# Optimization experiments

Measured on AMD Instinct MI355X. Metric: run time of the kernel, lower is better.

Reference implementation:

```python
"""Hybrid decoder block with parallel head groups (Hymba-style integration).

One layer:
  h   = RMSNorm(x)
  P   = h @ W_in        single combined projection, columns partitioned among
                        the stick-breaking group (q, k, v) and the GLA group
                        (q, k, v, low-rank gate stage 1, output gate)
  o_A = stick-breaking attention over 8 heads (head dim 64), strictly causal
  o_B = chunked gated linear attention over 4 heads (dk 64, dv 128)
  each group output is RMS-normalised per head (GLA additionally swish-gated),
  concatenated over head groups -> W_out -> residual add
  h   = RMSNorm(x); ConvFFN: up-proj -> causal depthwise conv (width 3)
        -> SiLU-gated product -> down-proj -> residual add
  final RMSNorm.
Inputs: x (BATCH, SEQ, D_MODEL) float32 plus per-layer stacked weights.
Output: (BATCH, SEQ, D_MODEL).
"""
import jax, jax.numpy as jnp
from jax import lax
import numpy as np

D_MODEL = 1024
BATCH = 32
SEQ = 2048
DEPTH = 1

SB_HEAD_DIM = 64
SB_WIDTH = D_MODEL // 2
SB_HEADS = SB_WIDTH // SB_HEAD_DIM
GLA_HEADS = 4
GLA_WIDTH = D_MODEL - SB_WIDTH
GLA_DV = GLA_WIDTH // GLA_HEADS
GLA_DK = GLA_DV // 2
GLA_KEY_WIDTH = GLA_HEADS * GLA_DK
GLA_GATE_RANK = 16
GLA_GATE_NORMALIZER = 16.0
GLA_CHUNK = 64
Q_BLOCK = 128
D_FF = 2816
CONV_WIDTH = 3
EPS = 1e-6

IN_SPLITS = (SB_WIDTH, SB_WIDTH, SB_WIDTH,
             GLA_KEY_WIDTH, GLA_KEY_WIDTH, GLA_WIDTH,
             GLA_GATE_RANK, GLA_WIDTH)
IN_COLS = sum(IN_SPLITS)


def rms_norm(x, g):
    xf = x.astype(jnp.float32)
    y = xf * lax.rsqrt(jnp.mean(xf * xf, axis=-1, keepdims=True) + EPS)
    return (y * g.astype(jnp.float32)).astype(x.dtype)


def head_rms_norm(o, g):
    B, H, S, d = o.shape
    of = o.astype(jnp.float32)
    of = of * lax.rsqrt(jnp.mean(of * of, axis=-1, keepdims=True) + EPS)
    of = jnp.transpose(of, (0, 2, 1, 3)).reshape(B, S, H * d)
    return (of * g.astype(jnp.float32)).astype(o.dtype)


def to_heads(t, n_heads):
    B, S, W = t.shape
    return jnp.transpose(t.reshape(B, S, n_heads, W // n_heads), (0, 2, 1, 3))


def stick_breaking_attention(q, k, v):
    """q, k, v: (B, H, S, d). A[t,s] = beta_ts * prod_{s<j<t}(1 - beta_tj), s < t."""
    B, H, S, d = q.shape
    scale = d ** -0.5
    outs = []
    for i in range(S // Q_BLOCK):
        q0 = i * Q_BLOCK
        kn = q0 + Q_BLOCK
        z = jnp.einsum('bhqd,bhkd->bhqk', q[:, :, q0:kn], k[:, :, :kn]).astype(jnp.float32) * scale
        t_idx = q0 + jnp.arange(Q_BLOCK)[:, None]
        s_idx = jnp.arange(kn)[None, :]
        strict = s_idx < t_idx
        log1m = jnp.where(strict, -jax.nn.softplus(z), 0.0)
        after = lax.cumsum(log1m, axis=3, reverse=True) - log1m
        w = jnp.where(strict, jnp.exp(jax.nn.log_sigmoid(z) + after), 0.0)
        outs.append(jnp.einsum('bhqk,bhkd->bhqd', w.astype(v.dtype), v[:, :, :kn]))
    return jnp.concatenate(outs, axis=2)


def gla_chunked(q, k, v, log_a):
    """q, k, log_a: (B, H, S, dk); v: (B, H, S, dv).
    S_t = diag(a_t) S_{t-1} + k_t^T v_t ; o_t = q_t S_t (inclusive of t)."""
    B, H, S, dk = q.shape
    dv = v.shape[-1]
    C = GLA_CHUNK
    N = S // C
    f32 = jnp.float32
    qf = q.astype(f32).reshape(B, H, N, C, dk) * (dk ** -0.5)
    kf = k.astype(f32).reshape(B, H, N, C, dk)
    vf = v.astype(f32).reshape(B, H, N, C, dv)
    b = jnp.cumsum(log_a.astype(f32).reshape(B, H, N, C, dk), axis=3)
    b_last = b[:, :, :, -1:, :]
    q_dec = qf * jnp.exp(b)
    k_inv = kf * jnp.exp(-b)
    k_end = kf * jnp.exp(b_last - b)
    causal = jnp.tril(jnp.ones((C, C), dtype=f32))
    attn = jnp.einsum('bhnik,bhnjk->bhnij', q_dec, k_inv) * causal
    o_intra = jnp.einsum('bhnij,bhnjv->bhniv', attn, vf)
    chunk_kv = jnp.einsum('bhnck,bhncv->bhnkv', k_end, vf)
    decay = jnp.exp(b_last[:, :, :, 0, :])

    def step(state, inp):
        kv_n, dec_n = inp
        return dec_n[..., None] * state + kv_n, state

    init = jnp.zeros((B, H, dk, dv), dtype=f32)
    _, prev = lax.scan(step, init, (jnp.moveaxis(chunk_kv, 2, 0), jnp.moveaxis(decay, 2, 0)))
    prev = jnp.moveaxis(prev, 0, 2)
    o_inter = jnp.einsum('bhnck,bhnkv->bhncv', q_dec, prev)
    return (o_intra + o_inter).reshape(B, H, S, dv).astype(v.dtype)


def causal_depthwise_conv(u, w, bias):
    S = u.shape[1]
    up = jnp.pad(u, ((0, 0), (CONV_WIDTH - 1, 0), (0, 0)))
    out = bias
    for tap in range(CONV_WIDTH):
        out = out + w[tap] * up[:, tap:tap + S]
    return out


def setup_inputs(seed: int = 0) -> dict:
    key = jax.random.key(seed)
    ks = jax.random.split(key, 16)
    nrm = lambda k, shape, s: jax.random.normal(k, shape, dtype=jnp.float32) * s
    gain = lambda k, shape: 1.0 + 0.02 * jax.random.normal(k, shape, dtype=jnp.float32)
    return {
        "x": nrm(ks[0], (BATCH, SEQ, D_MODEL), 1.0),
        "attn_norm_g": gain(ks[1], (DEPTH, D_MODEL)),
        "w_in": nrm(ks[2], (DEPTH, D_MODEL, IN_COLS), D_MODEL ** -0.5),
        "w_gate_up": nrm(ks[3], (DEPTH, GLA_GATE_RANK, GLA_KEY_WIDTH), GLA_GATE_RANK ** -0.5),
        "b_gate_up": nrm(ks[4], (DEPTH, GLA_KEY_WIDTH), 0.1),
        "sb_out_g": gain(ks[5], (DEPTH, SB_WIDTH)),
        "gla_out_g": gain(ks[6], (DEPTH, GLA_WIDTH)),
        "w_out": nrm(ks[7], (DEPTH, D_MODEL, D_MODEL), D_MODEL ** -0.5),
        "ffn_norm_g": gain(ks[8], (DEPTH, D_MODEL)),
        "w_ffn_up": nrm(ks[9], (DEPTH, D_MODEL, 2 * D_FF), D_MODEL ** -0.5),
        "conv_w": nrm(ks[10], (DEPTH, CONV_WIDTH, 2 * D_FF), CONV_WIDTH ** -0.5),
        "conv_b": nrm(ks[11], (DEPTH, 2 * D_FF), 0.01),
        "w_ffn_down": nrm(ks[12], (DEPTH, D_FF, D_MODEL), D_FF ** -0.5),
        "final_norm_g": gain(ks[13], (D_MODEL,)),
    }


def reference(x, attn_norm_g, w_in, w_gate_up, b_gate_up, sb_out_g, gla_out_g, w_out,
              ffn_norm_g, w_ffn_up, conv_w, conv_b, w_ffn_down, final_norm_g):
    offsets = list(np.cumsum(IN_SPLITS)[:-1])
    for l in range(DEPTH):
        h = rms_norm(x, attn_norm_g[l])
        proj = h @ w_in[l]
        sb_q, sb_k, sb_v, g_q, g_k, g_v, g_lr, g_og = jnp.split(proj, offsets, axis=-1)

        o_sb = stick_breaking_attention(to_heads(sb_q, SB_HEADS), to_heads(sb_k, SB_HEADS),
                                        to_heads(sb_v, SB_HEADS))
        o_sb = head_rms_norm(o_sb, sb_out_g[l])

        log_a = jax.nn.log_sigmoid((g_lr @ w_gate_up[l] + b_gate_up[l]).astype(jnp.float32)) / GLA_GATE_NORMALIZER
        o_gla = gla_chunked(to_heads(g_q, GLA_HEADS), to_heads(g_k, GLA_HEADS),
                            to_heads(g_v, GLA_HEADS), to_heads(log_a, GLA_HEADS))
        o_gla = head_rms_norm(o_gla, gla_out_g[l]) * jax.nn.silu(g_og)

        x = x + jnp.concatenate([o_sb, o_gla], axis=-1) @ w_out[l]

        h = rms_norm(x, ffn_norm_g[l])
        u = causal_depthwise_conv(h @ w_ffn_up[l], conv_w[l], conv_b[l])
        a, val = jnp.split(u, 2, axis=-1)
        x = x + (jax.nn.silu(a) * val) @ w_ffn_down[l]
    return rms_norm(x, final_norm_g)
```

## Files before the change

kernel.hip:

```cpp
#include <hip/hip_runtime.h>
#include <hip/hip_cooperative_groups.h>
#include <cstdio>
#include <cstdint>
namespace cg = cooperative_groups;

#define DI __device__ __forceinline__
#define LAS __attribute__((address_space(3)))
typedef unsigned short bf16_t;
typedef short bf16x8 __attribute__((ext_vector_type(8)));
typedef short s16x4 __attribute__((ext_vector_type(4)));
typedef float f32x4 __attribute__((ext_vector_type(4)));
typedef float f32x2 __attribute__((ext_vector_type(2)));
typedef float f32x16 __attribute__((ext_vector_type(16)));
typedef unsigned u32x4 __attribute__((ext_vector_type(4)));
typedef unsigned u32x2 __attribute__((ext_vector_type(2)));
typedef __bf16 bf16x2_t __attribute__((ext_vector_type(2)));

constexpr int T = 65536, SEQ = 2048, NB = 32, D = 1024;
constexpr int PP = 3072;
constexpr int Q_OFF = 0, K_OFF = 512, V_OFF = 1024, GQ_OFF = 1536, GK_OFF = 1792, GV_OFF = 2048, OG_OFF = 2560;
constexpr int N1 = 3328;
constexpr int DFF = 2816, NU = 5632;
constexpr float EPS = 1e-6f;
constexpr float LOG2E = 1.4426950408889634f;
constexpr float QSCALE = 0.125f * LOG2E;

constexpr size_t MiB = 1u << 20;
constexpr size_t WS_CTL = 0;
constexpr size_t WS_SSQ2 = 256 * 1024, WS_SSQ3 = 512 * 1024, WS_RSTD1 = 768 * 1024;
constexpr size_t WS_WIN = 2 * MiB, WS_WOUT = 9 * MiB, WS_WUP = 11 * MiB, WS_WDN = 22 * MiB;
constexpr size_t WS_HHEAD = 28 * MiB, WS_HTAIL = 39 * MiB;
constexpr size_t WS_XB = 64 * MiB;
constexpr size_t WS_PROJ = 192 * MiB;
constexpr size_t WS_B2 = 576 * MiB;
constexpr size_t WS_OCAT = 640 * MiB;
constexpr size_t WS_G = 192 * MiB;
constexpr size_t WS_END = 768 * MiB;

constexpr int GEMM_LDS = 131072;
constexpr int HALO_OFF = GEMM_LDS;
constexpr int MISC_OFF = HALO_OFF + 10240;
constexpr int LDS_BYTES = 147456;

DI unsigned cvt_pk_bf16(float lo, float hi) { f32x2 v = {lo, hi}; bf16x2_t b = __builtin_convertvector(v, bf16x2_t); return __builtin_bit_cast(unsigned, b); }
DI float bf2f(unsigned short v) { return __uint_as_float(((unsigned)v) << 16); }
DI float bflo(unsigned w) { return __uint_as_float(w << 16); }
DI float bfhi(unsigned w) { return __uint_as_float(w & 0xffff0000u); }
DI float fexp2(float x) { return __builtin_amdgcn_exp2f(x); }
DI float flog2(float x) { return __builtin_amdgcn_logf(x); }
DI float wave_sum(float v) {
#pragma unroll
    for (int o = 1; o < 64; o <<= 1) v += __shfl_xor(v, o);
    return v;
}
template <int CTRL, bool BC> DI float dppf(float old, float src) {
    return __int_as_float(__builtin_amdgcn_update_dpp(__float_as_int(old), __float_as_int(src), CTRL, 0xf, 0xf, BC));
}

namespace pg8 {
constexpr int BM = 256, BK = 64, HALF = 128, HTB = HALF * BK * 2, STAGE_BYTES = 8 * HTB, NXCD = 8, WGM = 8;
DI int lds_byte(int r, int c) { const int st = (r >> 4) * 2 + (c >> 5), rr = r & 15, cc = c & 31, ob = rr * 64 + cc * 2; return st * 1024 + (ob ^ (((ob >> 9) & 1) << 5)); }
DI void stage_rc(int b, int& R, int& C) { const int st = b / 1024, sb = b % 1024, swz = sb ^ (((sb >> 9) & 1) << 5); R = (st >> 1) * 16 + swz / 64; C = (st & 1) * 32 + (swz % 64) / 2; }
DI int perm32(int rho) { const int n = rho >> 4, i = rho & 15; return 8 * (i >> 2) + 4 * n + (i & 3); }
struct Unit { int pm, pn; };
struct Gemm { const bf16_t* A; const bf16_t* Bt; int M, N, K; };
struct StaticOrder {
    int nM, nN, nwg, G, c;
    DI void init(int M, int N, int G_, int c_) { nM = M / BM; nN = N / BM; nwg = nM * nN; G = G_; c = c_; }
    DI bool next(int i, Unit& u) const {
        const long L = (long)i * G + c; if (L >= nwg) return false;
        int wgid = (int)L; { const int q = nwg / NXCD, r = nwg % NXCD, xcd = wgid % NXCD, off = wgid / NXCD; wgid = (xcd < r ? xcd * (q + 1) : r * (q + 1) + (xcd - r) * q) + off; }
        const int nig = WGM * nN, gid = wgid / nig, fm = gid * WGM, gsz = (nM - fm) < WGM ? (nM - fm) : WGM;
        u.pm = fm + ((wgid % nig) % gsz); u.pn = (wgid % nig) / gsz; return true;
    }
};

template <class Epi, class Sched, bool ALIGN_EPI = true, bool SP2 = true>
DI void gemm_phase(LAS unsigned char* lds, const Gemm g, const Sched& S, const Epi& E) {
    const int tid = threadIdx.x, wid = __builtin_amdgcn_readfirstlane(tid >> 6), lane = tid & 63, wr = wid >> 2, wc = wid & 3, fr = lane & 15, fq = lane >> 4;
    const int K = g.K, nt = K / BK;
    unsigned voffA[2], voffB[2];
#pragma unroll
    for (int i = 0; i < 2; ++i) { int R, C; stage_rc(tid * 16 + i * 8192, R, C); const int Rb = Epi::PERM ? ((R & ~31) + perm32(R & 31)) : R;
        voffA[i] = (unsigned)(R * K + C) * 2u; voffB[i] = (unsigned)(Rb * K + C) * 2u; }
    const size_t kstep = (size_t)(BK * 2);
    const size_t hstep = (size_t)HALF * K * 2;
    const size_t tstep = 2 * hstep;
    const unsigned ldsw = (unsigned)wid * 1024u;
    const int aoff = lds_byte(wr * 64 + fr, fq * 8), boff = lds_byte(wc * 32 + fr, fq * 8);
#define PG8_SA(b, h) (((b) * 2 + (h)) * HTB)
#define PG8_SB(b, h) ((4 + (b) * 2 + (h)) * HTB)
#define PG8_STAGE(bufoff, gbase, voff) do { _Pragma("unroll") for (int _i = 0; _i < 2; ++_i) \
        __builtin_amdgcn_global_load_lds((const unsigned*)((const char*)(gbase) + (voff)[_i]), (LAS unsigned*)(lds + (bufoff) + ldsw + _i * 8192), 16, 0, 0); } while (0)
#define PG8_LDA(dst, b, h) do { _Pragma("unroll") for (int m = 0; m < 4; ++m) _Pragma("unroll") for (int k = 0; k < 2; ++k) dst[m][k] = *(const LAS bf16x8*)(lds + PG8_SA(b, h) + aoff + m * 2048 + k * 1024); } while (0)
#define PG8_LDB(dst, b, h) do { _Pragma("unroll") for (int n = 0; n < 2; ++n) _Pragma("unroll") for (int k = 0; k < 2; ++k) dst[n][k] = *(const LAS bf16x8*)(lds + PG8_SB(b, h) + boff + n * 2048 + k * 1024); } while (0)
#define PG8_MMA(ai, bj, At, Bt) do { __builtin_amdgcn_s_setprio(1); _Pragma("unroll") for (int m = 0; m < 4; ++m) _Pragma("unroll") for (int n = 0; n < 2; ++n) _Pragma("unroll") for (int k = 0; k < 2; ++k) \
        acc[ai][bj][m][n] = __builtin_amdgcn_mfma_f32_16x16x32_bf16(Bt[n][k], At[m][k], acc[ai][bj][m][n], 0, 0, 0); __builtin_amdgcn_s_setprio(0); } while (0)
#define PG8_WAIT_V(n) asm volatile("s_waitcnt vmcnt(" #n ")" ::: "memory")
#define PG8_WAIT_L(n) asm volatile("s_waitcnt lgkmcnt(" #n ")" ::: "memory")
#define PG8_BAR __builtin_amdgcn_s_barrier()
#define PG8_SCHED __builtin_amdgcn_sched_barrier(0)
    Unit cur, nxt; int ui = 0;
    if (!S.next(0, cur)) return;
    f32x4 acc[2][2][4][2];
#pragma unroll
    for (int a = 0; a < 2; ++a)
#pragma unroll
        for (int b = 0; b < 2; ++b)
#pragma unroll
            for (int m = 0; m < 4; ++m)
#pragma unroll
                for (int n = 0; n < 2; ++n) acc[a][b][m][n] = (f32x4){0.f, 0.f, 0.f, 0.f};
// ... 207 lines not shown
            const f32x4 wa0 = *(const f32x4*)(convw + ch + 4 * n), wa1 = *(const f32x4*)(convw + NU + ch + 4 * n), wa2 = *(const f32x4*)(convw + 2 * NU + ch + 4 * n), ba = *(const f32x4*)(convb + ch + 4 * n);
            const f32x4 wv0 = *(const f32x4*)(convw + DFF + ch + 4 * n), wv1 = *(const f32x4*)(convw + NU + DFF + ch + 4 * n), wv2 = *(const f32x4*)(convw + 2 * NU + DFF + ch + 4 * n), bv = *(const f32x4*)(convb + DFF + ch + 4 * n);
#pragma unroll
            for (int ai = 0; ai < 2; ++ai) {
                asm volatile("" ::: "memory"); __builtin_amdgcn_sched_barrier(0);
                f32x4 pa = {0.f, 0.f, 0.f, 0.f}, pv = {0.f, 0.f, 0.f, 0.f};
                if (fr >= 14) { const LAS float* hp = halo + ((2 * ai + wr) * 2 + (fr - 14)) * 256 + cl + 4 * n; pa = *(const LAS f32x4*)hp; pv = *(const LAS f32x4*)(hp + 128); }
#pragma unroll
                for (int m = 0; m < 4; ++m) {
                    asm volatile("" : "+v"(acc[ai][0][m][n]), "+v"(acc[ai][1][m][n]), "+v"(pa), "+v"(pv));
                    const f32x4 ca = acc[ai][0][m][n], cv = acc[ai][1][m][n];
                    const f32x4 a1 = rot_prev(ca, pa, fr, 1), a2 = rot_prev(ca, pa, fr, 2);
                    const f32x4 v1 = rot_prev(cv, pv, fr, 1), v2 = rot_prev(cv, pv, fr, 2);
                    const f32x4 a = ba + wa0 * a2 + wa1 * a1 + wa2 * ca;
                    const f32x4 v = bv + wv0 * v2 + wv1 * v1 + wv2 * cv;
                    f32x4 o;
#pragma unroll
                    for (int c = 0; c < 4; ++c) o[c] = a[c] * v[c] * __builtin_amdgcn_rcpf(1.f + fexp2(-a[c] * LOG2E));
                    acc[ai][0][m][n] = o; pa = ca; pv = cv;
                    asm volatile("" : "+v"(acc[ai][0][m][n]));
                }
            }
        }
#pragma unroll
        for (int ai = 0; ai < 2; ++ai)
#pragma unroll
            for (int m = 0; m < 4; ++m) { const f32x4 v0 = acc[ai][0][m][0], v1 = acc[ai][0][m][1];
                u32x4 w; w.x = cvt_pk_bf16(v0[0], v0[1]); w.y = cvt_pk_bf16(v0[2], v0[3]); w.z = cvt_pk_bf16(v1[0], v1[1]); w.w = cvt_pk_bf16(v1[2], v1[3]);
                *(u32x4*)(g + (size_t)(row0 + ai * 128 + m * 16) * DFF + ch) = w; }
    }
};

struct Args {
    const float* x; const float* attn_g; const float* w_in; const float* w_gate_up; const float* b_gate_up; const float* sb_g; const float* gla_g; const float* w_out;
    const float* ffn_g; const float* w_up; const float* conv_w; const float* conv_b; const float* w_down; const float* final_g;
    float* out; unsigned char* ws; int ph_lo, ph_hi, coop, pad;
};

DI void tr_item(const float* src, int ldsrc, const float* gain, float cscale, bf16_t* dst, int lddst, LAS float* scr, int lane) {
#pragma unroll 8
    for (int i = 0; i < 32; ++i) { const int kk = 2 * i + (lane >> 5); float v = src[(size_t)kk * ldsrc + (lane & 31)] * cscale; if (gain) v *= gain[kk]; scr[kk * 33 + (lane & 31)] = v; }
    asm volatile("s_waitcnt lgkmcnt(0)" ::: "memory");
    const int c = lane & 7;
#pragma unroll
    for (int j = 0; j < 4; ++j) { const int n = (lane >> 3) + 8 * j; const LAS float* s = scr + (8 * c) * 33 + n;
        u32x4 o; o.x = cvt_pk_bf16(s[0 * 33], s[1 * 33]); o.y = cvt_pk_bf16(s[2 * 33], s[3 * 33]); o.z = cvt_pk_bf16(s[4 * 33], s[5 * 33]); o.w = cvt_pk_bf16(s[6 * 33], s[7 * 33]);
        *(u32x4*)(dst + (size_t)n * lddst + 8 * c) = o; }
    asm volatile("s_waitcnt lgkmcnt(0)" ::: "memory");
}
DI void phase_prep(const Args& a, LAS unsigned char* lds) {
    const int tid = threadIdx.x, lane = tid & 63, wave = tid >> 6;
    const int gw = blockIdx.x * 8 + wave, NGW = gridDim.x * 8;
    LAS float* scr = (LAS float*)(lds + wave * 16384);
    bf16_t* Win = (bf16_t*)(a.ws + WS_WIN); bf16_t* Wout = (bf16_t*)(a.ws + WS_WOUT); bf16_t* Wup = (bf16_t*)(a.ws + WS_WUP); bf16_t* Wdn = (bf16_t*)(a.ws + WS_WDN);
    constexpr int I_IN = 16 * 96, I_OUT = 16 * 32, I_UP = 16 * 176, I_DN = 44 * 32, NIT = I_IN + I_OUT + I_UP + I_DN;
    for (int it = gw; it < NIT; it += NGW) {
        int r = it;
        if (r < I_IN) { const int kb = r / 96, nb = r % 96, k0 = 64 * kb, n0 = 32 * nb, c0 = n0 < 2560 ? n0 : n0 + 16;
            tr_item(a.w_in + (size_t)k0 * 3088 + c0, 3088, a.attn_g + k0, n0 < 512 ? QSCALE : 1.0f, Win + (size_t)n0 * D + k0, D, scr, lane); continue; }
        r -= I_IN;
        if (r < I_OUT) { const int kb = r / 32, nb = r % 32, k0 = 64 * kb, n0 = 32 * nb;
            tr_item(a.w_out + (size_t)k0 * D + n0, D, nullptr, 1.0f, Wout + (size_t)n0 * D + k0, D, scr, lane); continue; }
        r -= I_OUT;
        if (r < I_UP) { const int kb = r / 176, nb = r % 176, k0 = 64 * kb, n0 = 32 * nb, j = n0 >> 8, w = n0 & 255, c0 = w < 128 ? 128 * j + w : DFF + 128 * j + (w - 128);
            tr_item(a.w_up + (size_t)k0 * NU + c0, NU, a.ffn_g + k0, 1.0f, Wup + (size_t)n0 * D + k0, D, scr, lane); continue; }
        r -= I_UP;
        { const int kb = r / 32, nb = r % 32, k0 = 64 * kb, n0 = 32 * nb;
            tr_item(a.w_down + (size_t)k0 * D + n0, D, nullptr, 1.0f, Wdn + (size_t)n0 * DFF + k0, DFF, scr, lane); }
    }
    for (int it = blockIdx.x * 512 + tid; it < 256 * 128; it += gridDim.x * 512) {
        const int n = it >> 7, k0 = (it & 127) * 8;
        float wg[16];
#pragma unroll
        for (int r = 0; r < 16; ++r) wg[r] = a.w_gate_up[r * 256 + n];
        float o[8];
#pragma unroll
        for (int kk = 0; kk < 8; ++kk) { const float* wr_ = a.w_in + (size_t)(k0 + kk) * 3088 + 2560; float s = 0.f;
#pragma unroll
            for (int r4 = 0; r4 < 4; ++r4) { const f32x4 w4 = *(const f32x4*)(wr_ + 4 * r4); s += w4[0] * wg[4 * r4] + w4[1] * wg[4 * r4 + 1] + w4[2] * wg[4 * r4 + 2] + w4[3] * wg[4 * r4 + 3]; }
            o[kk] = s * a.attn_g[k0 + kk]; }
        u32x4 w; w.x = cvt_pk_bf16(o[0], o[1]); w.y = cvt_pk_bf16(o[2], o[3]); w.z = cvt_pk_bf16(o[4], o[5]); w.w = cvt_pk_bf16(o[6], o[7]);
        *(u32x4*)(Win + (size_t)(3072 + n) * D + k0) = w;
    }
    bf16_t* xb = (bf16_t*)(a.ws + WS_XB); float* rstd1 = (float*)(a.ws + WS_RSTD1);
    for (int m = gw; m < T; m += NGW) {
        const f32x4* xr = (const f32x4*)(a.x + (size_t)m * D) + lane; f32x4 v[4]; float s = 0.f;
#pragma unroll
        for (int j = 0; j < 4; ++j) { v[j] = xr[64 * j]; s += (v[j][0] * v[j][0] + v[j][1] * v[j][1]) + (v[j][2] * v[j][2] + v[j][3] * v[j][3]); }
        s = wave_sum(s);
        if (lane == 0) rstd1[m] = 1.0f / sqrtf(s * (1.0f / D) + EPS);
        u32x2* o8 = (u32x2*)(xb + (size_t)m * D) + lane;
#pragma unroll
        for (int j = 0; j < 4; ++j) { u32x2 w; w.x = cvt_pk_bf16(v[j][0], v[j][1]); w.y = cvt_pk_bf16(v[j][2], v[j][3]); o8[64 * j] = w; }
    }
}

#ifndef USE_TR
#define USE_TR 1
#endif
DI s16x4 gather4(const LAS unsigned char* base, int pitchB, int row0, int cbase, int lane) {
#if USE_TR
    const int i = lane & 15;
    const LAS unsigned char* p = base + (row0 + (i >> 2)) * pitchB + (cbase + 4 * (i & 3)) * 2;
    return __builtin_amdgcn_ds_read_tr16_b64_v4i16((LAS s16x4*)p);
#else
    const LAS unsigned char* p = base + row0 * pitchB + (cbase + (lane & 15)) * 2;
    s16x4 r;
    r[0] = *(const LAS short*)(p); r[1] = *(const LAS short*)(p + pitchB); r[2] = *(const LAS short*)(p + 2 * pitchB); r[3] = *(const LAS short*)(p + 3 * pitchB);
    return r;
#endif
}
DI bf16x8 cat8(s16x4 lo, s16x4 hi) { return __builtin_shufflevector(lo, hi, 0, 1, 2, 3, 4, 5, 6, 7); }
DI bf16x8 pack8(float a0, float a1, float a2, float a3, float a4, float a5, float a6, float a7) {
    u32x4 w; w.x = cvt_pk_bf16(a0, a1); w.y = cvt_pk_bf16(a2, a3); w.z = cvt_pk_bf16(a4, a5); w.w = cvt_pk_bf16(a6, a7); return __builtin_bit_cast(bf16x8, w);
}

constexpr int VPITCH = 144;
DI void sb_wave(const bf16_t* proj, bf16_t* ocat, const float* sbg, int b, int h, int q0, LAS unsigned char* vl, int lane) {
    const int r32 = lane & 31, h2 = lane >> 5;
    const size_t rowbase = (size_t)b * SEQ;
    bf16x8 qf[4];
    { const bf16_t* qp = proj + (rowbase + q0 + r32) * PP + Q_OFF + h * 64 + 8 * h2;
#pragma unroll
      for (int s = 0; s < 4; ++s) qf[s] = *(const bf16x8*)(qp + 16 * s); }
    f32x16 o0, o1;
#pragma unroll
    for (int r = 0; r < 16; ++r) { o0[r] = 0.f; o1[r] = 0.f; }
    float carry = 0.f;
    const int grp = (lane >> 4) & 1;
    for (int kt = q0 >> 5; kt >= 0; --kt) {
        const int k0 = kt * 32; const bool diag = (k0 == q0);
        bf16x8 kf[4];
        { const bf16_t* kp = proj + (rowbase + k0 + r32) * PP + K_OFF + h * 64 + 8 * h2;
#pragma unroll
          for (int s = 0; s < 4; ++s) kf[s] = *(const bf16x8*)(kp + 16 * s); }
        { const bf16_t* vp = proj + (rowbase + k0 + (lane >> 1)) * PP + V_OFF + h * 64 + 32 * (lane & 1);
          u32x4 v0 = *(const u32x4*)(vp), v1 = *(const u32x4*)(vp + 8), v2 = *(const u32x4*)(vp + 16), v3 = *(const u32x4*)(vp + 24);
          LAS unsigned char* dp = vl + (lane >> 1) * VPITCH + 64 * (lane & 1);
          *(LAS u32x4*)(dp) = v0; *(LAS u32x4*)(dp + 16) = v1; *(LAS u32x4*)(dp + 32) = v2; *(LAS u32x4*)(dp + 48) = v3; }
        f32x16 z;
#pragma unroll
        for (int r = 0; r < 16; ++r) z[r] = 0.f;
#pragma unroll
        for (int s = 0; s < 4; ++s) z = __builtin_amdgcn_mfma_f32_32x32x16_bf16(kf[s], qf[s], z, 0, 0, 0);
        float L[16];
#pragma unroll
        for (int r = 0; r < 16; ++r) {
            const float zz = z[r];
            float l = -(fmaxf(zz, 0.f) + flog2(1.f + fexp2(-fabsf(zz))));
            if (diag) { const int kvl = (r & 3) + 8 * (r >> 2) + 4 * h2; if (kvl >= r32) l = 0.f; }
            L[r] = l;
        }
        float sg[4], ps[4];
#pragma unroll
        for (int gi = 0; gi < 4; ++gi) { sg[gi] = (L[4 * gi] + L[4 * gi + 1]) + (L[4 * gi + 2] + L[4 * gi + 3]); ps[gi] = __shfl_xor(sg[gi], 32); }
        float e[4]; float run = 0.f;
#pragma unroll
        for (int gi = 3; gi >= 0; --gi) {
            const float hi = h2 ? sg[gi] : ps[gi], lo = h2 ? ps[gi] : sg[gi];
            const float e_hi = run; run += hi; const float e_lo = run; run += lo;
            e[gi] = h2 ? e_hi : e_lo;
        }
        float w[16];
#pragma unroll
        for (int gi = 0; gi < 4; ++gi) {
            float A = carry + e[gi];
#pragma unroll
            for (int j = 3; j >= 0; --j) {
                const int r = 4 * gi + j;
                float wv = fexp2(z[r] + L[r] + A);
                if (diag) { const int kvl = j + 8 * gi + 4 * h2; if (kvl >= r32) wv = 0.f; }
                w[r] = wv; A += L[r];
            }
        }
        carry += run;
        asm volatile("s_waitcnt lgkmcnt(0)" ::: "memory");
#pragma unroll
        for (int s = 0; s < 2; ++s) {
            const bf16x8 pf = pack8(w[8 * s], w[8 * s + 1], w[8 * s + 2], w[8 * s + 3], w[8 * s + 4], w[8 * s + 5], w[8 * s + 6], w[8 * s + 7]);
            const bf16x8 va = cat8(gather4(vl, VPITCH, 16 * s + 4 * h2, 16 * grp, lane), gather4(vl, VPITCH, 16 * s + 8 + 4 * h2, 16 * grp, lane));
            const bf16x8 vb = cat8(gather4(vl, VPITCH, 16 * s + 4 * h2, 32 + 16 * grp, lane), gather4(vl, VPITCH, 16 * s + 8 + 4 * h2, 32 + 16 * grp, lane));
            o0 = __builtin_amdgcn_mfma_f32_32x32x16_bf16(va, pf, o0, 0, 0, 0);
            o1 = __builtin_amdgcn_mfma_f32_32x32x16_bf16(vb, pf, o1, 0, 0, 0);
        }
        asm volatile("s_waitcnt lgkmcnt(0)" ::: "memory");
        if (__all(carry < -160.f)) break;
    }
    float ss = 0.f;
#pragma unroll
    for (int r = 0; r < 16; ++r) ss += o0[r] * o0[r] + o1[r] * o1[r];
    ss += __shfl_xor(ss, 32);
    const float rs = 1.0f / sqrtf(ss * (1.0f / 64.0f) + EPS);
    bf16_t* op = ocat + (rowbase + q0 + r32) * D + h * 64;
#pragma unroll
    for (int dt = 0; dt < 2; ++dt)
#pragma unroll
        for (int gi = 0; gi < 4; ++gi) {
            const int d = 32 * dt + 8 * gi + 4 * h2; const f32x4 gg = *(const f32x4*)(sbg + h * 64 + d);
            const f32x16& o = dt ? o1 : o0;
            u32x2 wv; wv.x = cvt_pk_bf16(o[4 * gi] * rs * gg[0], o[4 * gi + 1] * rs * gg[1]); wv.y = cvt_pk_bf16(o[4 * gi + 2] * rs * gg[2], o[4 * gi + 3] * rs * gg[3]);
            *(u32x2*)(op + d) = wv;
        }
}

constexpr int GP = 144, GVP = 272;
constexpr int G_QD = 0, G_KI = 64 * GP, G_KE = 2 * 64 * GP, G_V = 3 * 64 * GP, G_DEC = G_V + 64 * GVP, G_SSQ = G_DEC + 256, G_END = G_SSQ + 8 * 64 * 4;
DI void gla_unit(const Args& a, int b, int h, LAS unsigned char* lds) {
    const int tid = threadIdx.x, lane = tid & 63, w = tid >> 6, c = lane & 15, g = lane >> 4;
    const bf16_t* proj = (const bf16_t*)(a.ws + WS_PROJ); const float* b2 = (const float*)(a.ws + WS_B2); bf16_t* ocat = (bf16_t*)(a.ws + WS_OCAT);
    const size_t rowbase = (size_t)b * SEQ;
    f32x4 S[4];
#pragma unroll
    for (int dt = 0; dt < 4; ++dt) S[dt] = (f32x4){0.f, 0.f, 0.f, 0.f};
    const int si = tid >> 3, sc8 = (tid & 7) * 8, sv16 = (tid & 7) * 16;
    const f32x4 gg = *(const f32x4*)(a.gla_g + h * 128 + 16 * w + 4 * g);
    float s00;
    {
        LAS float* red = (LAS float*)(lds + G_END);
        const int cc = tid & 127, part = tid >> 7;
        const int col = cc < 64 ? 1536 + h * 64 + cc : 1792 + h * 64 + (cc - 64);
        const float* xr = a.x + rowbase * D; float s = 0.f;
        for (int k = 256 * part; k < 256 * part + 256; ++k) s += xr[k] * a.attn_g[k] * a.w_in[(size_t)k * 3088 + col];
        red[part * 128 + cc] = s;
        __syncthreads();
        if (tid < 128) red[512 + tid] = (red[tid] + red[128 + tid]) + (red[256 + tid] + red[384 + tid]);
        __syncthreads();
        const float rs1 = ((const float*)(a.ws + WS_RSTD1))[rowbase];
        s00 = wave_sum(red[512 + lane] * red[512 + 64 + lane]) * rs1 * rs1 * 0.125f;
        __syncthreads();
    }
    for (int n = 0; n < 32; ++n) {
        const size_t t0 = rowbase + 64 * n;
        {
            const size_t row = t0 + si;
            const u32x4 qv = *(const u32x4*)(proj + row * PP + GQ_OFF + h * 64 + sc8);
            const u32x4 kv = *(const u32x4*)(proj + row * PP + GK_OFF + h * 64 + sc8);
            const f32x4 ba = *(const f32x4*)(b2 + row * 256 + h * 64 + sc8), bb = *(const f32x4*)(b2 + row * 256 + h * 64 + sc8 + 4);
            const f32x4 la = *(const f32x4*)(b2 + (t0 + 63) * 256 + h * 64 + sc8), lb = *(const f32x4*)(b2 + (t0 + 63) * 256 + h * 64 + sc8 + 4);
            const u32x4 v0 = *(const u32x4*)(proj + row * PP + GV_OFF + h * 128 + sv16), v1 = *(const u32x4*)(proj + row * PP + GV_OFF + h * 128 + sv16 + 8);
            float qd[8], ki[8], ke[8];
#pragma unroll
            for (int j = 0; j < 4; ++j) {
                const unsigned qw = qv[j], kw = kv[j];
                const float bl = (2 * j < 4) ? ba[2 * j] : bb[2 * j - 4], bh = (2 * j + 1 < 4) ? ba[2 * j + 1] : bb[2 * j + 1 - 4];
                const float ll = (2 * j < 4) ? la[2 * j] : lb[2 * j - 4], lh = (2 * j + 1 < 4) ? la[2 * j + 1] : lb[2 * j + 1 - 4];
                qd[2 * j] = bflo(qw) * 0.125f * fexp2(bl); qd[2 * j + 1] = bfhi(qw) * 0.125f * fexp2(bh);
                ki[2 * j] = bflo(kw) * fexp2(-bl);         ki[2 * j + 1] = bfhi(kw) * fexp2(-bh);
                ke[2 * j] = bflo(kw) * fexp2(ll - bl);     ke[2 * j + 1] = bfhi(kw) * fexp2(lh - bh);
            }
            *(LAS bf16x8*)(lds + G_QD + si * GP + sc8 * 2) = pack8(qd[0], qd[1], qd[2], qd[3], qd[4], qd[5], qd[6], qd[7]);
            *(LAS bf16x8*)(lds + G_KI + si * GP + sc8 * 2) = pack8(ki[0], ki[1], ki[2], ki[3], ki[4], ki[5], ki[6], ki[7]);
            *(LAS bf16x8*)(lds + G_KE + si * GP + sc8 * 2) = pack8(ke[0], ke[1], ke[2], ke[3], ke[4], ke[5], ke[6], ke[7]);
            *(LAS u32x4*)(lds + G_V + si * GVP + sv16 * 2) = v0; *(LAS u32x4*)(lds + G_V + si * GVP + sv16 * 2 + 16) = v1;
            if (si == 0) { LAS float* dp = (LAS float*)(lds + G_DEC) + sc8;
#pragma unroll
                for (int j = 0; j < 4; ++j) { dp[j] = fexp2(la[j]); dp[4 + j] = fexp2(lb[j]); } }
        }
        __syncthreads();
        bf16x8 vT[2], Sb[2];
#pragma unroll
        for (int s = 0; s < 2; ++s) {
            vT[s] = cat8(gather4(lds + G_V, GVP, 32 * s + 4 * g, 16 * w, lane), gather4(lds + G_V, GVP, 32 * s + 16 + 4 * g, 16 * w, lane));
            Sb[s] = pack8(S[2 * s][0], S[2 * s][1], S[2 * s][2], S[2 * s][3], S[2 * s + 1][0], S[2 * s + 1][1], S[2 * s + 1][2], S[2 * s + 1][3]);
        }
        f32x4 o[4];
#pragma unroll
        for (int it = 0; it < 4; ++it) {
            const LAS unsigned char* qrow = lds + G_QD + (16 * it + c) * GP;
            const bf16x8 qn0 = *(const LAS bf16x8*)(qrow + 16 * g), qn1 = *(const LAS bf16x8*)(qrow + 64 + 16 * g);
            f32x4 P[4];
#pragma unroll
            for (int jt = 0; jt < 4; ++jt) {
                P[jt] = (f32x4){0.f, 0.f, 0.f, 0.f};
                if (jt <= it) {
                    const LAS unsigned char* krow = lds + G_KI + (16 * jt + c) * GP;
                    const bf16x8 k0 = *(const LAS bf16x8*)(krow + 16 * g), k1 = *(const LAS bf16x8*)(krow + 64 + 16 * g);
                    P[jt] = __builtin_amdgcn_mfma_f32_16x16x32_bf16(k0, qn0, P[jt], 0, 0, 0);
                    P[jt] = __builtin_amdgcn_mfma_f32_16x16x32_bf16(k1, qn1, P[jt], 0, 0, 0);
                    if (jt == it) {
#pragma unroll
                        for (int r = 0; r < 4; ++r) if (4 * g + r > c) P[jt][r] = 0.f;
                        if (it == 0 && n == 0 && lane == 0) P[jt][0] = s00;
                    }
                }
            }
            f32x4 acc = {0.f, 0.f, 0.f, 0.f};
            { const bf16x8 pb = pack8(P[0][0], P[0][1], P[0][2], P[0][3], P[1][0], P[1][1], P[1][2], P[1][3]);
              acc = __builtin_amdgcn_mfma_f32_16x16x32_bf16(vT[0], pb, acc, 0, 0, 0); }
            if (it >= 2) { const bf16x8 pb = pack8(P[2][0], P[2][1], P[2][2], P[2][3], P[3][0], P[3][1], P[3][2], P[3][3]);
              acc = __builtin_amdgcn_mfma_f32_16x16x32_bf16(vT[1], pb, acc, 0, 0, 0); }
#pragma unroll
            for (int s = 0; s < 2; ++s) {
                const s16x4 qa = *(const LAS s16x4*)(qrow + (32 * s + 4 * g) * 2), qb = *(const LAS s16x4*)(qrow + (32 * s + 16 + 4 * g) * 2);
                acc = __builtin_amdgcn_mfma_f32_16x16x32_bf16(Sb[s], cat8(qa, qb), acc, 0, 0, 0);
            }
            o[it] = acc;
        }
#pragma unroll
        for (int dt = 0; dt < 4; ++dt) {
            const f32x4 dec = *(const LAS f32x4*)(lds + G_DEC + (16 * dt + 4 * g) * 4);
            f32x4 sacc = S[dt] * dec;
#pragma unroll
            for (int s = 0; s < 2; ++s) {
                const bf16x8 ka = cat8(gather4(lds + G_KE, GP, 32 * s + 4 * g, 16 * dt, lane), gather4(lds + G_KE, GP, 32 * s + 16 + 4 * g, 16 * dt, lane));
                sacc = __builtin_amdgcn_mfma_f32_16x16x32_bf16(ka, vT[s], sacc, 0, 0, 0);
            }
            S[dt] = sacc;
        }
#pragma unroll
        for (int it = 0; it < 4; ++it) {
            float s = (o[it][0] * o[it][0] + o[it][1] * o[it][1]) + (o[it][2] * o[it][2] + o[it][3] * o[it][3]);
            s += __shfl_xor(s, 16); s += __shfl_xor(s, 32);
            if (g == 0) ((LAS float*)(lds + G_SSQ))[w * 64 + 16 * it + c] = s;
        }
        __syncthreads();
#pragma unroll
        for (int it = 0; it < 4; ++it) {
            const int i = 16 * it + c; float tot = 0.f;
#pragma unroll
            for (int ww = 0; ww < 8; ++ww) tot += ((const LAS float*)(lds + G_SSQ))[ww * 64 + i];
            const float rs = 1.0f / sqrtf(tot * (1.0f / 128.0f) + EPS);
            const size_t row = t0 + i;
            const u32x2 ogw = *(const u32x2*)(proj + row * PP + OG_OFF + h * 128 + 16 * w + 4 * g);
            float og[4] = {bflo(ogw.x), bfhi(ogw.x), bflo(ogw.y), bfhi(ogw.y)};
            float ov[4];
#pragma unroll
            for (int r = 0; r < 4; ++r) { const float sl = og[r] * __builtin_amdgcn_rcpf(1.f + fexp2(-og[r] * LOG2E)); ov[r] = o[it][r] * rs * gg[r] * sl; }
            u32x2 wv; wv.x = cvt_pk_bf16(ov[0], ov[1]); wv.y = cvt_pk_bf16(ov[2], ov[3]);
            *(u32x2*)(ocat + row * D + 512 + h * 128 + 16 * w + 4 * g) = wv;
        }
    }
    __syncthreads();
}

DI void phase_mix(const Args& a, LAS unsigned char* lds, int cidx = 0) {
    const int tid = threadIdx.x, lane = tid & 63, w = tid >> 6;
    unsigned* ctr = (unsigned*)(a.ws + WS_CTL) + 64 * cidx;
    volatile LAS unsigned* sh = (volatile LAS unsigned*)(lds + MISC_OFF);
    constexpr int NGLA = NB * 4, NSB = NB * 8 * 8, NUNIT = NGLA + NSB;
    for (;;) {
        if (tid == 0) sh[0] = atomicAdd(ctr, 1u);
        __syncthreads();
        const int u = (int)sh[0];
        __syncthreads();
        if (u >= NUNIT) break;
        if (u < NGLA) { gla_unit(a, u >> 2, u & 3, lds); }
        else {
            const int v = u - NGLA, bh = v >> 3, qb = 7 - (v & 7);
            sb_wave((const bf16_t*)(a.ws + WS_PROJ), (bf16_t*)(a.ws + WS_OCAT), a.sb_g, bh >> 3, bh & 7, qb * 256 + 32 * w, lds + w * 8192, lane);
        }
    }
}

DI void phase_fix(const Args& a) {
    const float* hh = (const float*)(a.ws + WS_HHEAD); const float* ht = (const float*)(a.ws + WS_HTAIL); bf16_t* g = (bf16_t*)(a.ws + WS_G);
    constexpr int PER = 2 * 704;
    for (int it = blockIdx.x * 512 + threadIdx.x; it < 256 * PER; it += gridDim.x * 512) {
        const int pm = it / PER, rem = it % PER, rr = rem / 704, ch = (rem % 704) * 4;
        if ((pm & 7) == 0) continue;
        const int j = ch >> 7, wv = ch & 127, pa = 256 * j + wv, pv = pa + 128;
        const float* t0 = ht + ((size_t)(pm - 1) * 2) * NU; const float* t1 = t0 + NU; const float* h0 = hh + ((size_t)pm * 2) * NU; const float* h1 = h0 + NU;
        const float *m2 = rr == 0 ? t0 : t1, *m1 = rr == 0 ? t1 : h0, *m0 = rr == 0 ? h0 : h1;
        const f32x4 a2 = *(const f32x4*)(m2 + pa), a1 = *(const f32x4*)(m1 + pa), a0 = *(const f32x4*)(m0 + pa);
        const f32x4 v2 = *(const f32x4*)(m2 + pv), v1 = *(const f32x4*)(m1 + pv), v0 = *(const f32x4*)(m0 + pv);
        const f32x4 wa0 = *(const f32x4*)(a.conv_w + ch), wa1 = *(const f32x4*)(a.conv_w + NU + ch), wa2 = *(const f32x4*)(a.conv_w + 2 * NU + ch), ba = *(const f32x4*)(a.conv_b + ch);
        const f32x4 wv0 = *(const f32x4*)(a.conv_w + DFF + ch), wv1 = *(const f32x4*)(a.conv_w + NU + DFF + ch), wv2 = *(const f32x4*)(a.conv_w + 2 * NU + DFF + ch), bv = *(const f32x4*)(a.conv_b + DFF + ch);
        const f32x4 av = ba + wa0 * a2 + wa1 * a1 + wa2 * a0, vv = bv + wv0 * v2 + wv1 * v1 + wv2 * v0;
        float o[4];
#pragma unroll
        for (int c = 0; c < 4; ++c) o[c] = av[c] * vv[c] * __builtin_amdgcn_rcpf(1.f + fexp2(-av[c] * LOG2E));
        u32x2 w; w.x = cvt_pk_bf16(o[0], o[1]); w.y = cvt_pk_bf16(o[2], o[3]);
        *(u32x2*)(g + (size_t)(pm * 256 + rr) * DFF + ch) = w;
    }
}

DI void phase_final(const Args& a) {
    const int lane = threadIdx.x & 63, gw = blockIdx.x * 8 + (threadIdx.x >> 6), NGW = gridDim.x * 8;
    const float* ssq3 = (const float*)(a.ws + WS_SSQ3);
    f32x4 gv[4];
#pragma unroll
    for (int j = 0; j < 4; ++j) gv[j] = ((const f32x4*)a.final_g)[lane + 64 * j];
    for (int m = gw; m < T; m += NGW) {
        const float rs = 1.0f / sqrtf(ssq3[m] * (1.0f / D) + EPS);
        f32x4* xr = (f32x4*)(a.out + (size_t)m * D) + lane;
#pragma unroll
        for (int j = 0; j < 4; ++j) { const f32x4 v = xr[64 * j]; xr[64 * j] = v * rs * gv[j]; }
    }
}

__global__ void __launch_bounds__(512, 2) fwd(Args a) {
    extern __shared__ __attribute__((aligned(16))) unsigned char smem[];
    LAS unsigned char* lds = (LAS unsigned char*)smem;
    const int lo = a.ph_lo, hi = a.ph_hi;
    const int G = gridDim.x, cu = blockIdx.x;
#ifndef PH_MASK
#define PH_MASK 255
#endif
#define IN(k) (((PH_MASK >> (k)) & 1) && lo <= (k) && (k) < hi)
#define SEAM(k) do { if (a.coop && IN(k) && IN((k) + 1)) { cg::this_grid().sync(); } } while (0)
    if (IN(0)) { phase_prep(a, lds);
#ifdef PROBE_P0
        cg::this_grid().sync(); phase_prep(a, lds);
#endif
    }
    SEAM(0);
    if (IN(1)) {
        pg8::Gemm g{(const bf16_t*)(a.ws + WS_XB), (const bf16_t*)(a.ws + WS_WIN), T, N1, D}; pg8::StaticOrder S; S.init(T, N1, G, cu);
// ... 74 lines not shown
```

Measured before the change: 2.444 ms.

## Prefetch next K/V and GLA chunk operands into registers, precompute first-row qk

The stick-breaking wave loop now issues the global loads for the next 32-key tile of K and V before running the current tile's MFMAs, so load latency is hidden behind compute. The GLA unit does the same for the next 64-token chunk's q/k/v/decay/output-gate operands. The per-(batch,head) first-row q·k dot product, previously recomputed inside each GLA unit with a block-wide reduction and extra barriers, is moved into the prep phase and stored in workspace. These changes raise register pressure, which may lower occupancy.

Measured after the change: 2.380 ms. 1.03x faster.

```diff
diff --git a/kernel.hip b/kernel.hip
--- a/kernel.hip
+++ b/kernel.hip
@@ -28,6 +28,7 @@
 constexpr size_t MiB = 1u << 20;
 constexpr size_t WS_CTL = 0;
 constexpr size_t WS_SSQ2 = 256 * 1024, WS_SSQ3 = 512 * 1024, WS_RSTD1 = 768 * 1024;
+constexpr size_t WS_QK0 = 1 * MiB;
 constexpr size_t WS_WIN = 2 * MiB, WS_WOUT = 9 * MiB, WS_WUP = 11 * MiB, WS_WDN = 22 * MiB;
 constexpr size_t WS_HHEAD = 28 * MiB, WS_HTAIL = 39 * MiB;
 constexpr size_t WS_XB = 64 * MiB;
@@ -401,6 +402,18 @@
         u32x4 w; w.x = cvt_pk_bf16(o[0], o[1]); w.y = cvt_pk_bf16(o[2], o[3]); w.z = cvt_pk_bf16(o[4], o[5]); w.w = cvt_pk_bf16(o[6], o[7]);
         *(u32x4*)(Win + (size_t)(3072 + n) * D + k0) = w;
     }
+    for (int it = gw; it < 256; it += NGW) {
+        const int b = it >> 3, cgp = it & 7, col = (cgp < 4 ? 1536 + 64 * cgp : 1792 + 64 * (cgp - 4)) + lane;
+        const float* xr = a.x + (size_t)b * SEQ * D; float s0 = 0.f, s1 = 0.f, s2 = 0.f, s3 = 0.f;
+#pragma unroll 4
+        for (int k = 0; k < D; k += 4) {
+            s0 += xr[k] * a.attn_g[k] * a.w_in[(size_t)k * 3088 + col];
+            s1 += xr[k + 1] * a.attn_g[k + 1] * a.w_in[(size_t)(k + 1) * 3088 + col];
+            s2 += xr[k + 2] * a.attn_g[k + 2] * a.w_in[(size_t)(k + 2) * 3088 + col];
+            s3 += xr[k + 3] * a.attn_g[k + 3] * a.w_in[(size_t)(k + 3) * 3088 + col];
+        }
+        ((float*)(a.ws + WS_QK0))[b * 512 + cgp * 64 + lane] = (s0 + s1) + (s2 + s3);
+    }
     bf16_t* xb = (bf16_t*)(a.ws + WS_XB); float* rstd1 = (float*)(a.ws + WS_RSTD1);
     for (int m = gw; m < T; m += NGW) {
         const f32x4* xr = (const f32x4*)(a.x + (size_t)m * D) + lane; f32x4 v[4]; float s = 0.f;
@@ -447,16 +460,28 @@
     for (int r = 0; r < 16; ++r) { o0[r] = 0.f; o1[r] = 0.f; }
     float carry = 0.f;
     const int grp = (lane >> 4) & 1;
+    bf16x8 kn[4]; u32x4 vn0, vn1, vn2, vn3;
+    { const int k0 = q0;
+      const bf16_t* kp = proj + (rowbase + k0 + r32) * PP + K_OFF + h * 64 + 8 * h2;
+#pragma unroll
+      for (int s = 0; s < 4; ++s) kn[s] = *(const bf16x8*)(kp + 16 * s);
+      const bf16_t* vp = proj + (rowbase + k0 + (lane >> 1)) * PP + V_OFF + h * 64 + 32 * (lane & 1);
+      vn0 = *(const u32x4*)(vp); vn1 = *(const u32x4*)(vp + 8); vn2 = *(const u32x4*)(vp + 16); vn3 = *(const u32x4*)(vp + 24); }
     for (int kt = q0 >> 5; kt >= 0; --kt) {
         const int k0 = kt * 32; const bool diag = (k0 == q0);
         bf16x8 kf[4];
-        { const bf16_t* kp = proj + (rowbase + k0 + r32) * PP + K_OFF + h * 64 + 8 * h2;
-#pragma unroll
-          for (int s = 0; s < 4; ++s) kf[s] = *(const bf16x8*)(kp + 16 * s); }
-        { const bf16_t* vp = proj + (rowbase + k0 + (lane >> 1)) * PP + V_OFF + h * 64 + 32 * (lane & 1);
-          u32x4 v0 = *(const u32x4*)(vp), v1 = *(const u32x4*)(vp + 8), v2 = *(const u32x4*)(vp + 16), v3 = *(const u32x4*)(vp + 24);
-          LAS unsigned char* dp = vl + (lane >> 1) * VPITCH + 64 * (lane & 1);
-          *(LAS u32x4*)(dp) = v0; *(LAS u32x4*)(dp + 16) = v1; *(LAS u32x4*)(dp + 32) = v2; *(LAS u32x4*)(dp + 48) = v3; }
+#pragma unroll
+        for (int s = 0; s < 4; ++s) kf[s] = kn[s];
+        { LAS unsigned char* dp = vl + (lane >> 1) * VPITCH + 64 * (lane & 1);
+          *(LAS u32x4*)(dp) = vn0; *(LAS u32x4*)(dp + 16) = vn1; *(LAS u32x4*)(dp + 32) = vn2; *(LAS u32x4*)(dp + 48) = vn3; }
+        if (kt > 0) {
+            const int k1 = k0 - 32;
+            const bf16_t* kp = proj + (rowbase + k1 + r32) * PP + K_OFF + h * 64 + 8 * h2;
+#pragma unroll
+            for (int s = 0; s < 4; ++s) kn[s] = *(const bf16x8*)(kp + 16 * s);
+            const bf16_t* vp = proj + (rowbase + k1 + (lane >> 1)) * PP + V_OFF + h * 64 + 32 * (lane & 1);
+            vn0 = *(const u32x4*)(vp); vn1 = *(const u32x4*)(vp + 8); vn2 = *(const u32x4*)(vp + 16); vn3 = *(const u32x4*)(vp + 24);
+        }
         f32x16 z;
 #pragma unroll
         for (int r = 0; r < 16; ++r) z[r] = 0.f;
@@ -535,28 +560,25 @@
     const f32x4 gg = *(const f32x4*)(a.gla_g + h * 128 + 16 * w + 4 * g);
     float s00;
     {
-        LAS float* red = (LAS float*)(lds + G_END);
-        const int cc = tid & 127, part = tid >> 7;
-        const int col = cc < 64 ? 1536 + h * 64 + cc : 1792 + h * 64 + (cc - 64);
-        const float* xr = a.x + rowbase * D; float s = 0.f;
-        for (int k = 256 * part; k < 256 * part + 256; ++k) s += xr[k] * a.attn_g[k] * a.w_in[(size_t)k * 3088 + col];
-        red[part * 128 + cc] = s;
-        __syncthreads();
-        if (tid < 128) red[512 + tid] = (red[tid] + red[128 + tid]) + (red[256 + tid] + red[384 + tid]);
-        __syncthreads();
+        const float* qk0 = (const float*)(a.ws + WS_QK0) + b * 512;
         const float rs1 = ((const float*)(a.ws + WS_RSTD1))[rowbase];
-        s00 = wave_sum(red[512 + lane] * red[512 + 64 + lane]) * rs1 * rs1 * 0.125f;
-        __syncthreads();
-    }
+        s00 = wave_sum(qk0[h * 64 + lane] * qk0[256 + h * 64 + lane]) * rs1 * rs1 * 0.125f;
+    }
+    u32x4 pqv, pkv, pv0, pv1; f32x4 pba, pbb, pla, plb; u32x2 pog[4];
+#define GLA_LOAD(nn) do { const size_t t0_ = rowbase + 64 * (nn), row_ = t0_ + si; \
+        pqv = *(const u32x4*)(proj + row_ * PP + GQ_OFF + h * 64 + sc8); pkv = *(const u32x4*)(proj + row_ * PP + GK_OFF + h * 64 + sc8); \
+        pba = *(const f32x4*)(b2 + row_ * 256 + h * 64 + sc8); pbb = *(const f32x4*)(b2 + row_ * 256 + h * 64 + sc8 + 4); \
+        pla = *(const f32x4*)(b2 + (t0_ + 63) * 256 + h * 64 + sc8); plb = *(const f32x4*)(b2 + (t0_ + 63) * 256 + h * 64 + sc8 + 4); \
+        pv0 = *(const u32x4*)(proj + row_ * PP + GV_OFF + h * 128 + sv16); pv1 = *(const u32x4*)(proj + row_ * PP + GV_OFF + h * 128 + sv16 + 8); \
+        _Pragma("unroll") for (int it_ = 0; it_ < 4; ++it_) pog[it_] = *(const u32x2*)(proj + (t0_ + 16 * it_ + c) * PP + OG_OFF + h * 128 + 16 * w + 4 * g); } while (0)
+    GLA_LOAD(0);
     for (int n = 0; n < 32; ++n) {
         const size_t t0 = rowbase + 64 * n;
+        u32x2 ogw[4];
         {
-            const size_t row = t0 + si;
-            const u32x4 qv = *(const u32x4*)(proj + row * PP + GQ_OFF + h * 64 + sc8);
-            const u32x4 kv = *(const u32x4*)(proj + row * PP + GK_OFF + h * 64 + sc8);
-            const f32x4 ba = *(const f32x4*)(b2 + row * 256 + h * 64 + sc8), bb = *(const f32x4*)(b2 + row * 256 + h * 64 + sc8 + 4);
-            const f32x4 la = *(const f32x4*)(b2 + (t0 + 63) * 256 + h * 64 + sc8), lb = *(const f32x4*)(b2 + (t0 + 63) * 256 + h * 64 + sc8 + 4);
-            const u32x4 v0 = *(const u32x4*)(proj + row * PP + GV_OFF + h * 128 + sv16), v1 = *(const u32x4*)(proj + row * PP + GV_OFF + h * 128 + sv16 + 8);
+            const u32x4 qv = pqv, kv = pkv; const f32x4 ba = pba, bb = pbb, la = pla, lb = plb; const u32x4 v0 = pv0, v1 = pv1;
+#pragma unroll
+            for (int it = 0; it < 4; ++it) ogw[it] = pog[it];
             float qd[8], ki[8], ke[8];
 #pragma unroll
             for (int j = 0; j < 4; ++j) {
@@ -575,6 +597,7 @@
 #pragma unroll
                 for (int j = 0; j < 4; ++j) { dp[j] = fexp2(la[j]); dp[4 + j] = fexp2(lb[j]); } }
         }
+        if (n + 1 < 32) GLA_LOAD(n + 1);
         __syncthreads();
         bf16x8 vT[2], Sb[2];
 #pragma unroll
@@ -640,8 +663,7 @@
             for (int ww = 0; ww < 8; ++ww) tot += ((const LAS float*)(lds + G_SSQ))[ww * 64 + i];
             const float rs = 1.0f / sqrtf(tot * (1.0f / 128.0f) + EPS);
             const size_t row = t0 + i;
-            const u32x2 ogw = *(const u32x2*)(proj + row * PP + OG_OFF + h * 128 + 16 * w + 4 * g);
-            float og[4] = {bflo(ogw.x), bfhi(ogw.x), bflo(ogw.y), bfhi(ogw.y)};
+            float og[4] = {bflo(ogw[it].x), bfhi(ogw[it].x), bflo(ogw[it].y), bfhi(ogw[it].y)};
             float ov[4];
 #pragma unroll
             for (int r = 0; r < 4; ++r) { const float sl = og[r] * __builtin_amdgcn_rcpf(1.f + fexp2(-og[r] * LOG2E)); ov[r] = o[it][r] * rs * gg[r] * sl; }
```
